# Performance work log

Hardware: AMD Instinct MI355X
Metric: run time of the kernel (lower is better)

The kernel has to match this reference:

```python
import jax, jax.numpy as jnp
from jax import lax
import numpy as np

D_MODEL = 1024
BATCH = 8
SEQ = 4096
DEPTH = 4

GRID_W = 64
CTX_LEN = 256
N_AB = (DEPTH + 1) // 2
N_C = DEPTH // 2
A_HEADS = 8
A_KV_HEADS = 2
A_HEAD_DIM = 64
A_WIDTH = A_HEADS * A_HEAD_DIM
A_KV_WIDTH = A_KV_HEADS * A_HEAD_DIM
WINDOW = 128
Q_BLOCK = WINDOW
ROPE_BASE = 10000.0
B_WIDTH = D_MODEL // 2
CONV_W = 3
AB_IN_WIDTH = 2 * A_WIDTH + 2 * A_KV_WIDTH + 4 * B_WIDTH
AB_OUT_WIDTH = A_WIDTH + B_WIDTH
C_HEADS = 8
C_KEY_DIM = 128
C_VAL_DIM = D_MODEL // C_HEADS
C_F_WIDTH = C_HEADS * C_KEY_DIM
C_I_WIDTH = C_HEADS * C_VAL_DIM
C_IN_WIDTH = 3 * C_F_WIDTH + 2 * C_I_WIDTH
CHUNK = 32
DEEPNORM_ALPHA = (2 * DEPTH) ** 0.25
DEEPNORM_BETA = (8 * DEPTH) ** -0.25
LN_EPS = 1e-5
RMS_EPS = 1e-6


def split_cols(p, widths):
    idx = [int(v) for v in np.cumsum(widths)[:-1]]
    return jnp.split(p, idx, axis=-1)


def layer_norm(x, g, b):
    xf = x.astype(jnp.float32)
    mu = xf.mean(-1, keepdims=True)
    var = jnp.square(xf - mu).mean(-1, keepdims=True)
    return ((xf - mu) * lax.rsqrt(var + LN_EPS) * g + b).astype(x.dtype)


def modulate(h, shift, scale):
    return h * (1 + scale) + shift


def rope_1d(x, pos):
    half = x.shape[-1] // 2
    freqs = ROPE_BASE ** (-jnp.arange(half, dtype=jnp.float32) / half)
    ang = pos.astype(jnp.float32)[:, None] * freqs[None, :]
    cos = jnp.cos(ang)[:, None, :].astype(x.dtype)
    sin = jnp.sin(ang)[:, None, :].astype(x.dtype)
    x1, x2 = x[..., :half], x[..., half:]
    return jnp.concatenate([x1 * cos - x2 * sin, x1 * sin + x2 * cos], axis=-1)


def axial_rope(x, row, col):
    half = x.shape[-1] // 2
    return jnp.concatenate([rope_1d(x[..., :half], row), rope_1d(x[..., half:], col)], axis=-1)


def heads(t, n_heads):
    return t.reshape(t.shape[0], t.shape[1], n_heads, A_HEAD_DIM)


def short_conv(u, w):
    pad = CONV_W // 2
    L = u.shape[1]
    up = jnp.pad(u, ((0, 0), (pad, pad), (0, 0)))
    y = up[:, 0:L] * w[0]
    for j in range(1, CONV_W):
        y = y + up[:, j:j + L] * w[j]
    return y


def window_attention(q, k, v, kc, vc, sink):
    B, L = q.shape[:2]
    n_blk = L // Q_BLOCK
    G = A_HEADS // A_KV_HEADS
    scale = A_HEAD_DIM ** -0.5
    lc = kc.shape[1]
    span = Q_BLOCK + 2 * WINDOW
    qb = q.reshape(B, n_blk, Q_BLOCK, A_KV_HEADS, G, A_HEAD_DIM).swapaxes(0, 1)
    kp = jnp.pad(k, ((0, 0), (WINDOW, WINDOW), (0, 0), (0, 0)))
    vp = jnp.pad(v, ((0, 0), (WINDOW, WINDOW), (0, 0), (0, 0)))
    rel = jnp.arange(span)[None, :] - WINDOW - jnp.arange(Q_BLOCK)[:, None]
    in_win = jnp.abs(rel) <= WINDOW
    sink_l = jnp.broadcast_to(sink.astype(jnp.float32).reshape(1, A_KV_HEADS, G, 1, 1),
                              (B, A_KV_HEADS, G, Q_BLOCK, 1))

    def one_block(args):
        n, q_n = args
        start = n * Q_BLOCK
        k_n = lax.dynamic_slice_in_dim(kp, start, span, axis=1)
        v_n = lax.dynamic_slice_in_dim(vp, start, span, axis=1)
        key_pos = start - WINDOW + jnp.arange(span)
        valid = in_win & ((key_pos >= 0) & (key_pos < L))[None, :]
        s_loc = jnp.einsum('bikgd,bjkd->bkgij', q_n, k_n).astype(jnp.float32) * scale
        s_loc = jnp.where(valid, s_loc, -jnp.inf)
        s_ctx = jnp.einsum('bikgd,bjkd->bkgij', q_n, kc).astype(jnp.float32) * scale
        p = jax.nn.softmax(jnp.concatenate([sink_l, s_ctx, s_loc], axis=-1), axis=-1).astype(v.dtype)
        return (jnp.einsum('bkgij,bjkd->bikgd', p[..., 1:1 + lc], vc)
                + jnp.einsum('bkgij,bjkd->bikgd', p[..., 1 + lc:], v_n))

    out = lax.map(one_block, (jnp.arange(n_blk), qb))
    return out.swapaxes(0, 1).reshape(B, L, A_WIDTH)


def context_attention(qc, kc, vc, sink):
    B, lc = qc.shape[:2]
    G = A_HEADS // A_KV_HEADS
    q = qc.reshape(B, lc, A_KV_HEADS, G, A_HEAD_DIM)
    s = jnp.einsum('bikgd,bjkd->bkgij', q, kc).astype(jnp.float32) * (A_HEAD_DIM ** -0.5)
    sink_l = jnp.broadcast_to(sink.astype(jnp.float32).reshape(1, A_KV_HEADS, G, 1, 1),
                              (B, A_KV_HEADS, G, lc, 1))
    p = jax.nn.softmax(jnp.concatenate([sink_l, s], axis=-1), axis=-1).astype(vc.dtype)
    return jnp.einsum('bkgij,bjkd->bikgd', p[..., 1:], vc).reshape(B, lc, A_WIDTH)


def ab_layer(x, xc, mod, mod_c, w_in, w_out, sink, conv_w, ln_g, ln_b, row, col, ctx_out):
    shift, scale, gate = jnp.split(mod, 3, axis=-1)
    shift_c, scale_c, gate_c = jnp.split(mod_c, 3, axis=-1)
    widths = (A_WIDTH, A_KV_WIDTH, A_KV_WIDTH, A_WIDTH, B_WIDTH, B_WIDTH, B_WIDTH, B_WIDTH)
    q, k, v, g_a, xb, b_g, c_g, g_b = split_cols(modulate(x, shift, scale) @ w_in, widths)
    hc = modulate(xc, shift_c, scale_c)
    if ctx_out:
        qc, kc, vc, g_ac, xbc, b_gc, c_gc, g_bc = split_cols(hc @ w_in, widths)
    else:
        kc, vc = split_cols(hc @ w_in[:, A_WIDTH:A_WIDTH + 2 * A_KV_WIDTH], (A_KV_WIDTH, A_KV_WIDTH))
    kc, vc = heads(kc, A_KV_HEADS), heads(vc, A_KV_HEADS)
    q = axial_rope(heads(q, A_HEADS), row, col)
    k = axial_rope(heads(k, A_KV_HEADS), row, col)
    o_a = window_attention(q, k, heads(v, A_KV_HEADS), kc, vc, sink)
    o_b = b_g * short_conv(c_g * xb, conv_w)
    y = jnp.concatenate([o_a * jax.nn.silu(g_a), o_b * jax.nn.silu(g_b)], axis=-1) @ w_out
    x_new = layer_norm(DEEPNORM_ALPHA * x + gate * y, ln_g, ln_b)
    if not ctx_out:
        return x_new, None
    o_ac = context_attention(heads(qc, A_HEADS), kc, vc, sink)
    o_bc = b_gc * short_conv(c_gc * xbc, conv_w)
    yc = jnp.concatenate([o_ac * jax.nn.silu(g_ac), o_bc * jax.nn.silu(g_bc)], axis=-1) @ w_out
    xc_new = layer_norm(DEEPNORM_ALPHA * xc + gate_c * yc, ln_g, ln_b)
    return x_new, xc_new


def to_heads(t, d):
    B, L, _ = t.shape
    return t.reshape(B, L, -1, d).transpose(0, 2, 1, 3).astype(jnp.float32)


def forget_terms(z, lb):
    lb = jnp.clip(lb.astype(jnp.float32), 0.0, 1.0).reshape(C_HEADS, 1, C_KEY_DIM)
    log_f = jnp.logaddexp(jnp.log(lb), jnp.log1p(-lb) + jax.nn.log_sigmoid(z))
    k = (1 - lb) * jax.nn.sigmoid(-z)
    return k, log_f


def hgrn2_scan(q, k, v, log_f, s0, with_outputs):
    B, H, L, dk = k.shape
    n = L // CHUNK
    chunks = lambda t: t.reshape(B, H, n, CHUNK, t.shape[-1])
    to_scan = lambda t: jnp.moveaxis(t, 2, 0)
    k, v, log_f = chunks(k), chunks(v), chunks(log_f)
    b = jnp.cumsum(log_f, axis=3)
    b_last = b[:, :, :, -1:, :]
    k_state = k * jnp.exp(b_last - b)
    decay = jnp.exp(b_last[:, :, :, 0, :])
    if with_outputs:
        q = chunks(q)
        q_inter = q * jnp.exp(b)
        tri = jnp.tril(jnp.ones((CHUNK, CHUNK), dtype=bool))[:, :, None]

        def step(s, xs):
            q_n, k_n, v_n, b_n, qi_n, ks_n, d_n = xs
            o_inter = jnp.einsum('bhcd,bhde->bhce', qi_n, s)
            diff = b_n[:, :, :, None, :] - b_n[:, :, None, :, :]
            w = jnp.exp(jnp.where(tri, diff, -jnp.inf))
            scores = jnp.einsum('bhcd,bhsd,bhcsd->bhcs', q_n, k_n, w)
            o_n = o_inter + jnp.einsum('bhcs,bhse->bhce', scores, v_n)
            return d_n[..., None] * s + jnp.einsum('bhcd,bhce->bhde', ks_n, v_n), o_n

        s_final, o = lax.scan(step, s0, (to_scan(q), to_scan(k), to_scan(v), to_scan(b),
                                         to_scan(q_inter), to_scan(k_state), to_scan(decay)))
        o = jnp.moveaxis(o, 0, 2).reshape(B, H, L, v.shape[-1])
        return o, s_final

    def step_state(s, xs):
        k_n, v_n, d_n = xs
        return d_n[..., None] * s + jnp.einsum('bhcd,bhce->bhde', k_n, v_n), None

    s_final, _ = lax.scan(step_state, s0, (to_scan(k_state), to_scan(v), to_scan(decay)))
    return None, s_final


def hgrn2_direction(q, i, z, lb, qc, ic, zc, ctx_out, reverse):
    flip = (lambda t: jnp.flip(t, axis=2)) if reverse else (lambda t: t)
    B = i.shape[0]
    kc, lfc = forget_terms(zc, lb)
    s0 = jnp.zeros((B, C_HEADS, C_KEY_DIM, C_VAL_DIM), jnp.float32)
    oc, s_ctx = hgrn2_scan(flip(qc) if ctx_out else None, flip(kc), flip(ic), flip(lfc), s0, ctx_out)
    k, lf = forget_terms(z, lb)
    o, _ = hgrn2_scan(flip(q), flip(k), flip(i), flip(lf), s_ctx, True)
    return flip(o), (flip(oc) if ctx_out else None)


def hgrn2_readout(o, g, g_norm, w_out):
    on = o * lax.rsqrt(jnp.mean(o * o, axis=-1, keepdims=True) + RMS_EPS) * g_norm
    B, H, L, dv = on.shape
    return (on.transpose(0, 2, 1, 3).reshape(B, L, H * dv).astype(g.dtype) * jax.nn.silu(g)) @ w_out


def c_layer(x, xc, mod, mod_c, w_in, w_out, lb_f, lb_b, g_norm, ln_g, ln_b, ctx_out):
    shift, scale, gate = jnp.split(mod, 3, axis=-1)
    shift_c, scale_c, gate_c = jnp.split(mod_c, 3, axis=-1)
    widths = (C_F_WIDTH, C_F_WIDTH, C_F_WIDTH, C_I_WIDTH, C_I_WIDTH)
    q, zf, zb, i, g = split_cols(modulate(x, shift, scale) @ w_in, widths)
    hc = modulate(xc, shift_c, scale_c)
    if ctx_out:
        qc, zfc, zbc, ic, gc = split_cols(hc @ w_in, widths)
        qc = jax.nn.silu(to_heads(qc, C_KEY_DIM)) * (C_KEY_DIM ** -0.5)
    else:
        zfc, zbc, ic = split_cols(hc @ w_in[:, C_F_WIDTH:3 * C_F_WIDTH + C_I_WIDTH],
                                  (C_F_WIDTH, C_F_WIDTH, C_I_WIDTH))
        qc = None
    q = jax.nn.silu(to_heads(q, C_KEY_DIM)) * (C_KEY_DIM ** -0.5)
    i, zf, zb = to_heads(i, C_VAL_DIM), to_heads(zf, C_KEY_DIM), to_heads(zb, C_KEY_DIM)
    ic, zfc, zbc = to_heads(ic, C_VAL_DIM), to_heads(zfc, C_KEY_DIM), to_heads(zbc, C_KEY_DIM)
    o_f, oc_f = hgrn2_direction(q, i, zf, lb_f, qc, ic, zfc, ctx_out, reverse=False)
    o_b, oc_b = hgrn2_direction(q, i, zb, lb_b, qc, ic, zbc, ctx_out, reverse=True)
    y = hgrn2_readout(o_f + o_b, g, g_norm, w_out)
    x_new = layer_norm(DEEPNORM_ALPHA * x + gate * y, ln_g, ln_b)
    if not ctx_out:
        return x_new, None
    yc = hgrn2_readout(oc_f + oc_b, gc, g_norm, w_out)
    xc_new = layer_norm(DEEPNORM_ALPHA * xc + gate_c * yc, ln_g, ln_b)
    return x_new, xc_new


def setup_inputs(seed: int = 0) -> dict:
    key = jax.random.key(seed)
    ks = jax.random.split(key, 16)
    nrm = lambda k, shape, s: jax.random.normal(k, shape, jnp.float32) * s
    ab_col_scale = jnp.concatenate([
        jnp.ones((A_WIDTH + A_KV_WIDTH,), jnp.float32),
        jnp.full((A_KV_WIDTH,), DEEPNORM_BETA, jnp.float32),
# ... rest of the reference not shown
```

## Files before the change

### kernel.hip

```cpp
#include <hip/hip_runtime.h>
#include <hip/hip_cooperative_groups.h>
#include <cstdio>
#include <cstdint>
namespace cg = cooperative_groups;
namespace pg8 {
#define PG8_LAS __attribute__((address_space(3)))
typedef unsigned short bf16_t;
typedef short bf16x8 __attribute__((ext_vector_type(8)));
typedef float f32x4 __attribute__((ext_vector_type(4)));
typedef unsigned u32x4 __attribute__((ext_vector_type(4)));
constexpr int BM = 256, BK = 64, HALF = 128, HTB = HALF * BK * 2  , STAGE_BYTES = 8 * HTB, NXCD = 8, WGM = 8;

__host__ __device__ __forceinline__ int lds_byte(int r, int c) { const int st = (r >> 4) * 2 + (c >> 5), rr = r & 15, cc = c & 31, ob = rr * 64 + cc * 2; return st * 1024 + (ob ^ (((ob >> 9) & 1) << 5)); }
__host__ __device__ __forceinline__ void stage_rc(int b, int& R, int& C) { const int st = b / 1024, sb = b % 1024, swz = sb ^ (((sb >> 9) & 1) << 5); R = (st >> 1) * 16 + swz / 64; C = (st & 1) * 32 + (swz % 64) / 2; }
__host__ __device__ __forceinline__ int perm32(int rho) { const int n = rho >> 4, i = rho & 15; return 8 * (i >> 2) + 4 * n + (i & 3); }

struct Unit { int pm, pn; };
struct Gemm { const bf16_t* A; const bf16_t* Bt; int M, N, K; };

struct StaticOrder {
    int nM, nN, nwg, G, c;
    __host__ __device__ void init(int M, int N, int G_, int c_) { nM = M / BM; nN = N / BM; nwg = nM * nN; G = G_; c = c_; }
    __host__ __device__ bool next(int i, Unit& u) const {
        const long L = (long)i * G + c; if (L >= nwg) return false;
// ... 95 lines not shown
            }
        }
        if constexpr (ALIGN_EPI) { if (wr == 0) PG8_BAR; }
        if constexpr (!Epi::AFTER_DRAIN) { E(acc, cur, wr, wc, fr, fq); S.done(cur); }
        if (!has_next) break;
#pragma unroll
        for (int a = 0; a < 2; ++a)
#pragma unroll
            for (int b = 0; b < 2; ++b)
#pragma unroll
                for (int m = 0; m < 4; ++m)
#pragma unroll
                    for (int n = 0; n < 2; ++n) acc[a][b][m][n] = (f32x4){0.f, 0.f, 0.f, 0.f};
        cur = nxt; cA = nA; cB = nB; ++ui;
        if constexpr (ALIGN_EPI) { if (wr == 1) PG8_BAR; }
    }
    PG8_WAIT_V(0);
    if constexpr (!ALIGN_EPI) { if (wr == 0) PG8_BAR; }
    PG8_BAR;
    if constexpr (Epi::AFTER_DRAIN) { E.fused(acc, cur, wr, wc, fr, fq, lds, wid, lane); S.done(cur); }
#undef PG8_SA
#undef PG8_SB
#undef PG8_STAGE
#undef PG8_LDA
#undef PG8_LDB
#undef PG8_MMA
#undef PG8_WAIT_V
#undef PG8_WAIT_L
#undef PG8_BAR
#undef PG8_SCHED
}
}

#ifndef PG8_SP2
#define PG8_SP2 true
#endif
#ifndef PG8_ALIGN
#define PG8_ALIGN true
#endif

constexpr int DM = 1024, NB = 8, SEQ = 4096, CTXL = 256, DEPTH = 4;
constexpr int MLAT = NB * SEQ, MCTX = NB * CTXL, MTOT = MLAT + MCTX;
constexpr int NAB = 3328, NCC = 5120;
constexpr float LN_EPS = 1e-5f, RMS_EPS = 1e-6f;
constexpr float DN_ALPHA = 1.681792830507429f;
constexpr float QSCALE = 0.125f * 1.4426950408889634f;
constexpr float LOG2E = 1.4426950408889634f;
constexpr int NWAVES = 8, NTHR = 512;

constexpr size_t MiB = 1u << 20;
constexpr size_t WS_WINAB = 1 * MiB, WS_WOUTAB = 14 * MiB, WS_WINC = 18 * MiB, WS_WOUTC = 38 * MiB;
constexpr size_t WS_MOD = 42 * MiB, WS_LB = 42 * MiB + 512 * 1024, WS_ROPE = 42 * MiB + 640 * 1024;
constexpr size_t WS_XC = 44 * MiB;
constexpr size_t WS_HU = 52 * MiB;
constexpr size_t WS_PROJ = 120 * MiB;
constexpr size_t WS_END = 460 * MiB;
constexpr int LDS_BYTES = 147456;

#define LAS __attribute__((address_space(3)))
typedef unsigned short bf16_t;
typedef short bf16x8 __attribute__((ext_vector_type(8)));
typedef float f32x4 __attribute__((ext_vector_type(4)));
typedef float f32x16 __attribute__((ext_vector_type(16)));
typedef unsigned u32x4 __attribute__((ext_vector_type(4)));
typedef unsigned u32x2 __attribute__((ext_vector_type(2)));
typedef float f32x2_t __attribute__((ext_vector_type(2)));
typedef __bf16 bf16x2_t __attribute__((ext_vector_type(2)));
typedef _Float16 f16x2_t __attribute__((ext_vector_type(2)));

__device__ __forceinline__ unsigned pkbf(float lo, float hi) { f32x2_t v = {lo, hi}; bf16x2_t b = __builtin_convertvector(v, bf16x2_t); return __builtin_bit_cast(unsigned, b); }
__device__ __forceinline__ unsigned pkh(float lo, float hi) { f32x2_t v = {lo, hi}; f16x2_t b = __builtin_convertvector(v, f16x2_t); return __builtin_bit_cast(unsigned, b); }
__device__ __forceinline__ unsigned short f2bf1(float f) { return (unsigned short)(pkbf(f, 0.f) & 0xffffu); }
__device__ __forceinline__ float bf2f(unsigned short u) { return __uint_as_float((unsigned)u << 16); }
__device__ __forceinline__ float bflo(unsigned u) { return __uint_as_float(u << 16); }
__device__ __forceinline__ float bfhi(unsigned u) { return __uint_as_float(u & 0xffff0000u); }
__device__ __forceinline__ float h2f(unsigned short u) { return (float)__builtin_bit_cast(_Float16, u); }
__device__ __forceinline__ float silu_f(float x) { return x / (1.f + __expf(-x)); }
__device__ __forceinline__ float wave_sum(float v) {
#pragma unroll
    for (int o = 1; o < 64; o <<= 1) v += __shfl_xor(v, o);
    return v;
}

struct EpiAB {
    static constexpr bool PERM = false, AFTER_DRAIN = false;
    bf16_t* P; const float* rope;
    __device__ __forceinline__ void operator()(const pg8::f32x4 (&acc)[2][2][4][2], const pg8::Unit& u, int wr, int wc, int fr, int fq) const {
        const int row0 = u.pm * 256 + wr * 64 + fr;
        const int col0 = u.pn * 256 + wc * 32 + 4 * fq;
        const bool latent = u.pm < (MLAT / 256);
        const bool any_rope = latent && (u.pn <= 2);
#pragma unroll
        for (int ai = 0; ai < 2; ++ai)
#pragma unroll
            for (int m = 0; m < 4; ++m) {
                const int row = row0 + ai * 128 + m * 16;
                f32x4 cs0 = {1.f, 0.f, 1.f, 0.f}, cs1 = {1.f, 0.f, 1.f, 0.f};
                if (any_rope) {
                    const int t = row & (SEQ - 1); const int pos = (wc & 1) ? (t & 63) : (t >> 6);
                    const float* rp = rope + (pos * 16 + 4 * fq) * 2;
                    cs0 = *(const f32x4*)rp; cs1 = *(const f32x4*)(rp + 4);
                }
                bf16_t* rowp = P + (size_t)row * NAB + col0;
#pragma unroll
                for (int bj = 0; bj < 2; ++bj) {
                    const int colbase = u.pn * 256 + bj * 128;
                    f32x4 a = acc[ai][bj][m][0], b = acc[ai][bj][m][1];
                    if (latent && colbase < 640) {
                        f32x4 o1, o2;
                        o1[0] = a[0] * cs0[0] - b[0] * cs0[1]; o2[0] = a[0] * cs0[1] + b[0] * cs0[0];
                        o1[1] = a[1] * cs0[2] - b[1] * cs0[3]; o2[1] = a[1] * cs0[3] + b[1] * cs0[2];
                        o1[2] = a[2] * cs1[0] - b[2] * cs1[1]; o2[2] = a[2] * cs1[1] + b[2] * cs1[0];
                        o1[3] = a[3] * cs1[2] - b[3] * cs1[3]; o2[3] = a[3] * cs1[3] + b[3] * cs1[2];
                        a = o1; b = o2;
                    }
                    if (colbase < 512) { a = a * QSCALE; b = b * QSCALE; }
                    u32x2 w0, w1; w0.x = pkbf(a[0], a[1]); w0.y = pkbf(a[2], a[3]); w1.x = pkbf(b[0], b[1]); w1.y = pkbf(b[2], b[3]);
                    *(u32x2*)(rowp + bj * 128) = w0; *(u32x2*)(rowp + bj * 128 + 16) = w1;
                }
            }
    }
};
struct EpiC {
    static constexpr bool PERM = false, AFTER_DRAIN = false;
    bf16_t* P;
    __device__ __forceinline__ void operator()(const pg8::f32x4 (&acc)[2][2][4][2], const pg8::Unit& u, int wr, int wc, int fr, int fq) const {
        const int row0 = u.pm * 256 + wr * 64 + fr;
        const int col0 = u.pn * 256 + wc * 32 + 4 * fq;
        const int type = u.pn >> 2;
#pragma unroll
        for (int ai = 0; ai < 2; ++ai)
#pragma unroll
            for (int m = 0; m < 4; ++m) {
                bf16_t* rowp = P + (size_t)(row0 + ai * 128 + m * 16) * NCC + col0;
#pragma unroll
                for (int bj = 0; bj < 2; ++bj)
#pragma unroll
                    for (int n = 0; n < 2; ++n) {
                        f32x4 v = acc[ai][bj][m][n]; u32x2 w;
                        if (type == 0) {
#pragma unroll
                            for (int j = 0; j < 4; ++j) v[j] = silu_f(v[j]) * 0.08838834764831845f;
                            w.x = pkbf(v[0], v[1]); w.y = pkbf(v[2], v[3]);
                        } else if (type == 1 || type == 2) { w.x = pkh(v[0], v[1]); w.y = pkh(v[2], v[3]); }
                        else { w.x = pkbf(v[0], v[1]); w.y = pkbf(v[2], v[3]); }
                        *(u32x2*)(rowp + bj * 128 + n * 16) = w;
                    }
            }
    }
};
struct EpiOut {
    static constexpr bool PERM = false, AFTER_DRAIN = false;
    const float* xlat; const float* xctx; const float* gate; float* V;
    __device__ __forceinline__ void operator()(const pg8::f32x4 (&acc)[2][2][4][2], const pg8::Unit& u, int wr, int wc, int fr, int fq) const {
        const int row0 = u.pm * 256 + wr * 64 + fr;
        const int col0 = u.pn * 256 + wc * 32 + 4 * fq;
        const bool latent = u.pm < (MLAT / 256);
        const int mr = latent ? (u.pm >> 4) : 8;
        f32x4 g4[2][2];
#pragma unroll
        for (int bj = 0; bj < 2; ++bj)
#pragma unroll
            for (int n = 0; n < 2; ++n) g4[bj][n] = *(const f32x4*)(gate + (size_t)mr * 3072 + col0 + bj * 128 + n * 16);
#pragma unroll
        for (int ai = 0; ai < 2; ++ai)
#pragma unroll
            for (int m = 0; m < 4; ++m) {
                const int row = row0 + ai * 128 + m * 16;
                const float* xr = (latent ? xlat + (size_t)row * DM : xctx + (size_t)(row - MLAT) * DM) + col0;
                float* vr = V + (size_t)row * DM + col0;
#pragma unroll
                for (int bj = 0; bj < 2; ++bj)
#pragma unroll
                    for (int n = 0; n < 2; ++n) {
                        const f32x4 x4 = *(const f32x4*)(xr + bj * 128 + n * 16);
                        *(f32x4*)(vr + bj * 128 + n * 16) = x4 * DN_ALPHA + g4[bj][n] * acc[ai][bj][m][n];
                    }
            }
    }
};

__device__ __forceinline__ unsigned f2bf_bits(float f) { unsigned u = __builtin_bit_cast(unsigned, f); return (u + 0x7fffu + ((u >> 16) & 1u)) >> 16; }
__device__ __forceinline__ unsigned pk2(float lo, float hi) { return f2bf_bits(lo) | (f2bf_bits(hi) << 16); }
__device__ __forceinline__ void transpose_item(const float* W, int K, int N, bf16_t* WT, LAS float* scr, int item, int lane) {
    const int nblk = N / 32, kb = item / nblk, nb = item % nblk, k0 = 64 * kb, n0 = 32 * nb;
#pragma unroll 8
    for (int i = 0; i < 32; ++i) { const int kk = 2 * i + (lane >> 5); scr[kk * 33 + (lane & 31)] = W[(size_t)(k0 + kk) * N + n0 + (lane & 31)]; }
    asm volatile("s_waitcnt lgkmcnt(0)" ::: "memory");
    const int c = lane & 7;
#pragma unroll
    for (int j = 0; j < 4; ++j) { const int n = (lane >> 3) + 8 * j; const LAS float* s = scr + (8 * c) * 33 + n;
        u32x4 o; o.x = pk2(s[0 * 33], s[1 * 33]); o.y = pk2(s[2 * 33], s[3 * 33]); o.z = pk2(s[4 * 33], s[5 * 33]); o.w = pk2(s[6 * 33], s[7 * 33]);
        *(u32x4*)(WT + (size_t)(n0 + n) * K + k0 + 8 * c) = o; }
    asm volatile("s_waitcnt lgkmcnt(0)" ::: "memory");
}

struct Args {
    const float* x; const float* c; const float* ctx; const float* c_ctx; const float* w_ada; const float* b_ada; const float* ln_g; const float* ln_b;
    const float* w_in_ab; const float* w_out_ab; const float* sink_ab; const float* conv_ab; const float* w_in_c; const float* w_out_c; const float* lb_c; const float* gnorm_c;
    float* out; unsigned char* ws;
};

__device__ __forceinline__ void prologue_a(const Args& a, LAS unsigned char* lds, int tid, int bid, int G) {
    const int lane = tid & 63, wid = tid >> 6;
    float* mod = (float*)(a.ws + WS_MOD);
    for (int item = bid; item < 192; item += G) {
        const int l = item / 48, cgp = item % 48, col = cgp * 64 + lane;
        LAS float* s = (LAS float*)lds;
        for (int i = tid; i < 9 * 1024; i += NTHR) { const int r = i >> 10, k = i & 1023; const float cv = r < 8 ? a.c[r * 1024 + k] : a.c_ctx[k]; s[i] = silu_f(cv); }
        __syncthreads();
        const float* W = a.w_ada + (size_t)l * 1024 * 3072 + col;
        float acc[9];
#pragma unroll
        for (int r = 0; r < 9; ++r) acc[r] = 0.f;
        const int kbeg = wid * 128;
#pragma unroll 2
        for (int k = kbeg; k < kbeg + 128; k += 4) {
            const float w0 = W[(size_t)k * 3072], w1 = W[(size_t)(k + 1) * 3072], w2 = W[(size_t)(k + 2) * 3072], w3 = W[(size_t)(k + 3) * 3072];
#pragma unroll
            for (int r = 0; r < 9; ++r) { const f32x4 sv = *(const LAS f32x4*)(s + r * 1024 + k); acc[r] += sv[0] * w0 + sv[1] * w1 + sv[2] * w2 + sv[3] * w3; }
        }
        LAS float* red = (LAS float*)(lds + 40960);
#pragma unroll
        for (int r = 0; r < 9; ++r) red[(wid * 9 + r) * 64 + lane] = acc[r];
        __syncthreads();
        for (int t = tid; t < 576; t += NTHR) {
            const int r = t >> 6, cc = t & 63; float sum = 0.f;
#pragma unroll
            for (int w = 0; w < 8; ++w) sum += red[(w * 9 + r) * 64 + cc];
            mod[((size_t)l * 9 + r) * 3072 + cgp * 64 + cc] = sum + a.b_ada[l * 3072 + cgp * 64 + cc];
        }
        __syncthreads();
    }
    if (bid == G - 1) {
        float* lbv = (float*)(a.ws + WS_LB);
        for (int i = tid; i < 2048; i += NTHR) { const int d = i >> 10, cch = i & 1023; const float l0 = a.lb_c[(d * 2 + 0) * 1024 + cch], l1 = a.lb_c[(d * 2 + 1) * 1024 + cch];
            lbv[(d * 2 + 0) * 1024 + cch] = 0.f; lbv[(d * 2 + 1) * 1024 + cch] = 1.f / (1.f + __expf(l0 - l1)); }
// ... 124 lines not shown
            for (int r = 0; r < 16; ++r) mx = fmaxf(mx, s1[r]);
            mx = fmaxf(mx, __shfl_xor(mx, 32));
            const float mnew = fmaxf(mrun, mx), alpha = __builtin_amdgcn_exp2f(mrun - mnew);
            mrun = mnew;
            float ls = 0.f;
#pragma unroll
            for (int r = 0; r < 16; ++r) { s0[r] = __builtin_amdgcn_exp2f(s0[r] - mnew); s1[r] = __builtin_amdgcn_exp2f(s1[r] - mnew); ls += s0[r] + s1[r]; }
            lrun = lrun * alpha + ls;
#pragma unroll
            for (int r = 0; r < 16; ++r) { o0[r] *= alpha; o1[r] *= alpha; }
#pragma unroll
            for (int sub = 0; sub < 2; ++sub)
#pragma unroll
                for (int st = 0; st < 2; ++st) {
                    u32x4 pw;
                    if (sub == 0) { pw.x = pkbf(s0[8 * st + 0], s0[8 * st + 1]); pw.y = pkbf(s0[8 * st + 2], s0[8 * st + 3]); pw.z = pkbf(s0[8 * st + 4], s0[8 * st + 5]); pw.w = pkbf(s0[8 * st + 6], s0[8 * st + 7]); }
                    else          { pw.x = pkbf(s1[8 * st + 0], s1[8 * st + 1]); pw.y = pkbf(s1[8 * st + 2], s1[8 * st + 3]); pw.z = pkbf(s1[8 * st + 4], s1[8 * st + 5]); pw.w = pkbf(s1[8 * st + 6], s1[8 * st + 7]); }
                    const bf16x8 pb = __builtin_bit_cast(bf16x8, pw);
                    const int kc = 32 * sub + 16 * st + 4 * hi;
                    {
                        const LAS bf16_t* vp = Vt + (buf * 64 + q32) * AT_VP + kc;
                        u32x4 aw; const u32x2 lo = *(const LAS u32x2*)vp, hh = *(const LAS u32x2*)(vp + 8); aw.x = lo.x; aw.y = lo.y; aw.z = hh.x; aw.w = hh.y;
                        o0 = __builtin_amdgcn_mfma_f32_32x32x16_bf16(__builtin_bit_cast(bf16x8, aw), pb, o0, 0, 0, 0);
                    }
                    {
                        const LAS bf16_t* vp = Vt + (buf * 64 + 32 + q32) * AT_VP + kc;
                        u32x4 aw; const u32x2 lo = *(const LAS u32x2*)vp, hh = *(const LAS u32x2*)(vp + 8); aw.x = lo.x; aw.y = lo.y; aw.z = hh.x; aw.w = hh.y;
                        o1 = __builtin_amdgcn_mfma_f32_32x32x16_bf16(__builtin_bit_cast(bf16x8, aw), pb, o1, 0, 0, 0);
                    }
                }
            if (i + 1 < nt) AT_STORE(buf ^ 1);
            __syncthreads();
        }
#undef AT_LOAD
#undef AT_STORE
        const float linv = 1.f / (lrun + __shfl_xor(lrun, 32));
#pragma unroll
        for (int r = 0; r < 16; ++r) { Os[q32 * AT_OP + crow(r, hi)] = o0[r] * linv; Os[q32 * AT_OP + 32 + crow(r, hi)] = o1[r] * linv; }
        asm volatile("s_waitcnt lgkmcnt(0)" ::: "memory");
#pragma unroll
        for (int it = 0; it < 4; ++it) {
            const int qq = it * 8 + (lane >> 3), ch = lane & 7;
            const f32x4 x0 = *(const LAS f32x4*)(Os + qq * AT_OP + ch * 8), x1 = *(const LAS f32x4*)(Os + qq * AT_OP + ch * 8 + 4);
            const size_t row = (size_t)(qrow0 + qq);
            const u32x4 gw = *(const u32x4*)(P + row * NAB + 768 + h * 64 + ch * 8);
            u32x4 w;
            w.x = pkbf(x0[0] * silu_f(bflo(gw.x)), x0[1] * silu_f(bfhi(gw.x))); w.y = pkbf(x0[2] * silu_f(bflo(gw.y)), x0[3] * silu_f(bfhi(gw.y)));
            w.z = pkbf(x1[0] * silu_f(bflo(gw.z)), x1[1] * silu_f(bfhi(gw.z))); w.w = pkbf(x1[2] * silu_f(bflo(gw.w)), x1[3] * silu_f(bfhi(gw.w)));
            *(u32x4*)(U + row * DM + h * 64 + ch * 8) = w;
        }
        asm volatile("s_waitcnt lgkmcnt(0)" ::: "memory");
    }
}
__device__ __forceinline__ void conv_phase(const bf16_t* __restrict__ P, const float* __restrict__ cw, bf16_t* __restrict__ U, int tid, int bid, int G) {
    const long total = (long)MTOT * 64;
    for (long idx = (long)bid * NTHR + tid; idx < total; idx += (long)G * NTHR) {
        const int ch = (int)(idx & 63); const int m = (int)(idx >> 6);
        int t, L; if (m < MLAT) { t = m & (SEQ - 1); L = SEQ; } else { t = (m - MLAT) & (CTXL - 1); L = CTXL; }
        const bf16_t* pr = P + (size_t)m * NAB + ch * 8;
        const u32x4 xb1 = *(const u32x4*)(pr + 1280), cg1 = *(const u32x4*)(pr + 2304), bg = *(const u32x4*)(pr + 1792), gb = *(const u32x4*)(pr + 2816);
        u32x4 xb0 = {0u, 0u, 0u, 0u}, cg0 = {0u, 0u, 0u, 0u}, xb2 = {0u, 0u, 0u, 0u}, cg2 = {0u, 0u, 0u, 0u};
        if (t > 0) { xb0 = *(const u32x4*)(pr - NAB + 1280); cg0 = *(const u32x4*)(pr - NAB + 2304); }
        if (t < L - 1) { xb2 = *(const u32x4*)(pr + NAB + 1280); cg2 = *(const u32x4*)(pr + NAB + 2304); }
        const float* w0 = cw + ch * 8; const float* w1 = cw + 512 + ch * 8; const float* w2 = cw + 1024 + ch * 8;
        const f32x4 w0a = *(const f32x4*)w0, w0b = *(const f32x4*)(w0 + 4), w1a = *(const f32x4*)w1, w1b = *(const f32x4*)(w1 + 4), w2a = *(const f32x4*)w2, w2b = *(const f32x4*)(w2 + 4);
        float o[8];
#define CV(j, XB0, CG0, XB1, CG1, XB2, CG2, BG, GB, W0, W1, W2, LOHI) { const float y = W0 * (LOHI(XB0) * LOHI(CG0)) + W1 * (LOHI(XB1) * LOHI(CG1)) + W2 * (LOHI(XB2) * LOHI(CG2)); o[j] = LOHI(BG) * y * silu_f(LOHI(GB)); }
        CV(0, xb0.x, cg0.x, xb1.x, cg1.x, xb2.x, cg2.x, bg.x, gb.x, w0a[0], w1a[0], w2a[0], bflo)
        CV(1, xb0.x, cg0.x, xb1.x, cg1.x, xb2.x, cg2.x, bg.x, gb.x, w0a[1], w1a[1], w2a[1], bfhi)
        CV(2, xb0.y, cg0.y, xb1.y, cg1.y, xb2.y, cg2.y, bg.y, gb.y, w0a[2], w1a[2], w2a[2], bflo)
        CV(3, xb0.y, cg0.y, xb1.y, cg1.y, xb2.y, cg2.y, bg.y, gb.y, w0a[3], w1a[3], w2a[3], bfhi)
        CV(4, xb0.z, cg0.z, xb1.z, cg1.z, xb2.z, cg2.z, bg.z, gb.z, w0b[0], w1b[0], w2b[0], bflo)
        CV(5, xb0.z, cg0.z, xb1.z, cg1.z, xb2.z, cg2.z, bg.z, gb.z, w0b[1], w1b[1], w2b[1], bfhi)
        CV(6, xb0.w, cg0.w, xb1.w, cg1.w, xb2.w, cg2.w, bg.w, gb.w, w0b[2], w1b[2], w2b[2], bflo)
        CV(7, xb0.w, cg0.w, xb1.w, cg1.w, xb2.w, cg2.w, bg.w, gb.w, w0b[3], w1b[3], w2b[3], bfhi)
#undef CV
        u32x4 w; w.x = pkbf(o[0], o[1]); w.y = pkbf(o[2], o[3]); w.z = pkbf(o[4], o[5]); w.w = pkbf(o[6], o[7]);
        *(u32x4*)(U + (size_t)m * DM + 512 + ch * 8) = w;
    }
}
constexpr int SC_QP = 136, SC_TP = 40;
constexpr int SC_QI = 0, SC_QA = SC_QI + 32 * SC_QP * 2, SC_KA = SC_QA + 32 * SC_QP * 2, SC_KST = SC_KA + 32 * SC_QP * 2, SC_VT = SC_KST + 128 * SC_TP * 2,
              SC_PM = SC_VT + 128 * SC_TP * 2, SC_DEC = SC_PM + 32 * SC_TP * 2, SC_BUF = SC_DEC + 512;
__device__ __forceinline__ void scan_phase(LAS unsigned char* lds, bf16_t* P, const float* __restrict__ lbv, int tid, int bid, int G) {
    const int lane = tid & 63, w = tid >> 6, d16 = lane & 15, quad = lane >> 4;
    for (int item = bid; item < 128; item += G) {
        const int dir = item & 1, bh = item >> 1, b = bh >> 3, h = bh & 7;
        const int d = 16 * w + d16;
        const float lb = lbv[dir * 2048 + h * 128 + d], omlb = 1.f - lb;
        const int zcol = (dir ? 2048 : 1024) + h * 128, qcol = h * 128, icol = 3072 + h * 128;
        f32x4 S[8];
#pragma unroll
        for (int i = 0; i < 8; ++i) S[i] = (f32x4){0.f, 0.f, 0.f, 0.f};
        unsigned short zr[8], qr[8]; u32x4 vreg;
        const int vp = tid >> 4, vch = tid & 15;
#define SC_ROWBASE(n) ((n) < 8 ? MLAT + b * CTXL + (dir ? 224 - 32 * (n) : 32 * (n)) : b * SEQ + (dir ? 4064 - 32 * ((n) - 8) : 32 * ((n) - 8)))
#define SC_LOAD(n) do { const int rb_ = SC_ROWBASE(n); \
            _Pragma("unroll") for (int i = 0; i < 8; ++i) { const int c_ = 8 * quad + i; const bf16_t* rp_ = P + (size_t)(rb_ + (dir ? 31 - c_ : c_)) * NCC; zr[i] = rp_[zcol + d]; qr[i] = rp_[qcol + d]; } \
            vreg = *(const u32x4*)(P + (size_t)(rb_ + vp) * NCC + icol + vch * 8); } while (0)
        SC_LOAD(0);
        for (int n = 0; n < 136; ++n) {
            LAS unsigned char* B = lds + (n & 1) * SC_BUF;
            LAS bf16_t* QI = (LAS bf16_t*)(B + SC_QI); LAS bf16_t* QA = (LAS bf16_t*)(B + SC_QA); LAS bf16_t* KA = (LAS bf16_t*)(B + SC_KA);
            LAS bf16_t* KST = (LAS bf16_t*)(B + SC_KST); LAS bf16_t* VT = (LAS bf16_t*)(B + SC_VT); LAS bf16_t* PM = (LAS bf16_t*)(B + SC_PM); LAS float* DEC = (LAS float*)(B + SC_DEC);
            const int rb = SC_ROWBASE(n);
            {
                float lf[8], kk[8];
#pragma unroll
                for (int i = 0; i < 8; ++i) {
                    const float z = h2f(zr[i]); const float e = __expf(-fabsf(z)); const float r1 = 1.f / (1.f + e);
                    const float sg = z >= 0.f ? r1 : e * r1, sgm = z >= 0.f ? e * r1 : r1;
                    lf[i] = __logf(lb + omlb * sg); kk[i] = omlb * sgm;
                }
                float cs[8]; float run = 0.f;
#pragma unroll
                for (int i = 0; i < 8; ++i) { run += lf[i]; cs[i] = run; }
                const float t0 = __shfl(run, d16), t1 = __shfl(run, d16 + 16), t2 = __shfl(run, d16 + 32), t3 = __shfl(run, d16 + 48);
                const float off = (quad > 0 ? t0 : 0.f) + (quad > 1 ? t1 : 0.f) + (quad > 2 ? t2 : 0.f);
                const float blast = (t0 + t1) + (t2 + t3), bref = t0 + t1;
                unsigned ksw[4];
#pragma unroll
                for (int i = 0; i < 8; i += 2) {
                    float ksv[2];
#pragma unroll
                    for (int jj = 0; jj < 2; ++jj) {
                        const int ii = i + jj; const float bi = cs[ii] + off; const float qv = bf2f(qr[ii]); const int c = 8 * quad + ii;
                        QI[c * SC_QP + d] = f2bf1(qv * __expf(bi)); QA[c * SC_QP + d] = f2bf1(qv * __expf(bi - bref)); KA[c * SC_QP + d] = f2bf1(kk[ii] * __expf(bref - bi));
                        ksv[jj] = kk[ii] * __expf(blast - bi);
                    }
                    ksw[i >> 1] = pkbf(ksv[0], ksv[1]);
                }
                *(LAS u32x4*)(KST + d * SC_TP + 8 * quad) = (u32x4){ksw[0], ksw[1], ksw[2], ksw[3]};
                if (quad == 0) DEC[d] = __expf(blast);
                const int cv = dir ? 31 - vp : vp;
                LAS bf16_t* vd = VT + (vch * 8) * SC_TP + cv;
                vd[0 * SC_TP] = (bf16_t)(vreg.x & 0xffffu); vd[1 * SC_TP] = (bf16_t)(vreg.x >> 16); vd[2 * SC_TP] = (bf16_t)(vreg.y & 0xffffu); vd[3 * SC_TP] = (bf16_t)(vreg.y >> 16);
                vd[4 * SC_TP] = (bf16_t)(vreg.z & 0xffffu); vd[5 * SC_TP] = (bf16_t)(vreg.z >> 16); vd[6 * SC_TP] = (bf16_t)(vreg.w & 0xffffu); vd[7 * SC_TP] = (bf16_t)(vreg.w >> 16);
            }
            if (n + 1 < 136) SC_LOAD(n + 1);
            __syncthreads();
            if (w < 4) {
                const int ct = w >> 1, st = w & 1;
                f32x4 sc = {0.f, 0.f, 0.f, 0.f};
                if (st <= ct) {
#pragma unroll
                    for (int k4 = 0; k4 < 4; ++k4) {
                        const bf16x8 av = *(const LAS bf16x8*)(QA + (16 * ct + d16) * SC_QP + 32 * k4 + 8 * quad);
                        const bf16x8 bv = *(const LAS bf16x8*)(KA + (16 * st + d16) * SC_QP + 32 * k4 + 8 * quad);
                        sc = __builtin_amdgcn_mfma_f32_16x16x32_bf16(av, bv, sc, 0, 0, 0);
                    }
                }
#pragma unroll
                for (int r = 0; r < 4; ++r) { const int cc = 16 * ct + 4 * quad + r, ss = 16 * st + d16; PM[cc * SC_TP + ss] = f2bf1(ss <= cc ? sc[r] : 0.f); }
            }
            f32x4 O0 = {0.f, 0.f, 0.f, 0.f}, O1 = {0.f, 0.f, 0.f, 0.f};
#pragma unroll
            for (int k4 = 0; k4 < 4; ++k4) {
                u32x4 bw; bw.x = pkbf(S[2 * k4][0], S[2 * k4][1]); bw.y = pkbf(S[2 * k4][2], S[2 * k4][3]); bw.z = pkbf(S[2 * k4 + 1][0], S[2 * k4 + 1][1]); bw.w = pkbf(S[2 * k4 + 1][2], S[2 * k4 + 1][3]);
                const bf16x8 bv = __builtin_bit_cast(bf16x8, bw);
                {
                    const LAS bf16_t* ap = QI + d16 * SC_QP + 32 * k4 + 4 * quad;
                    u32x4 aw; const u32x2 lo = *(const LAS u32x2*)ap, hh = *(const LAS u32x2*)(ap + 16); aw.x = lo.x; aw.y = lo.y; aw.z = hh.x; aw.w = hh.y;
                    O0 = __builtin_amdgcn_mfma_f32_16x16x32_bf16(__builtin_bit_cast(bf16x8, aw), bv, O0, 0, 0, 0);
                }
                {
                    const LAS bf16_t* ap = QI + (16 + d16) * SC_QP + 32 * k4 + 4 * quad;
                    u32x4 aw; const u32x2 lo = *(const LAS u32x2*)ap, hh = *(const LAS u32x2*)(ap + 16); aw.x = lo.x; aw.y = lo.y; aw.z = hh.x; aw.w = hh.y;
                    O1 = __builtin_amdgcn_mfma_f32_16x16x32_bf16(__builtin_bit_cast(bf16x8, aw), bv, O1, 0, 0, 0);
                }
            }
            __syncthreads();
            const bf16x8 vB = *(const LAS bf16x8*)(VT + (16 * w + d16) * SC_TP + 8 * quad);
            O0 = __builtin_amdgcn_mfma_f32_16x16x32_bf16(*(const LAS bf16x8*)(PM + d16 * SC_TP + 8 * quad), vB, O0, 0, 0, 0);
            O1 = __builtin_amdgcn_mfma_f32_16x16x32_bf16(*(const LAS bf16x8*)(PM + (16 + d16) * SC_TP + 8 * quad), vB, O1, 0, 0, 0);
#pragma unroll
            for (int r = 0; r < 4; ++r) {
                const int c0 = 4 * quad + r, c1 = 16 + c0;
                P[(size_t)(rb + (dir ? 31 - c0 : c0)) * NCC + zcol + 16 * w + d16] = f2bf1(O0[r]);
                P[(size_t)(rb + (dir ? 31 - c1 : c1)) * NCC + zcol + 16 * w + d16] = f2bf1(O1[r]);
            }
#pragma unroll
            for (int dt = 0; dt < 8; ++dt) {
                const f32x4 dc = *(const LAS f32x4*)(DEC + 16 * dt + 4 * quad);
                const bf16x8 kA = *(const LAS bf16x8*)(KST + (16 * dt + d16) * SC_TP + 8 * quad);
                S[dt] = __builtin_amdgcn_mfma_f32_16x16x32_bf16(kA, vB, S[dt] * dc, 0, 0, 0);
            }
        }
#undef SC_LOAD
#undef SC_ROWBASE
        __syncthreads();
    }
}
__device__ __forceinline__ void readout_phase(const bf16_t* __restrict__ P, const float* __restrict__ gn, bf16_t* __restrict__ U, int mrows, int tid, int bid, int G) {
    const long total = (long)mrows * 128;
    for (long idx = (long)bid * NTHR + tid; idx < total; idx += (long)G * NTHR) {
        const int ch = (int)(idx & 15), h = (int)((idx >> 4) & 7); const int m = (int)(idx >> 7);
        const bf16_t* pr = P + (size_t)m * NCC + h * 128 + ch * 8;
        const u32x4 of = *(const u32x4*)(pr + 1024), ob = *(const u32x4*)(pr + 2048), gg = *(const u32x4*)(pr + 4096);
        float o[8];
        o[0] = bflo(of.x) + bflo(ob.x); o[1] = bfhi(of.x) + bfhi(ob.x); o[2] = bflo(of.y) + bflo(ob.y); o[3] = bfhi(of.y) + bfhi(ob.y);
        o[4] = bflo(of.z) + bflo(ob.z); o[5] = bfhi(of.z) + bfhi(ob.z); o[6] = bflo(of.w) + bflo(ob.w); o[7] = bfhi(of.w) + bfhi(ob.w);
        float ss = 0.f;
#pragma unroll
        for (int j = 0; j < 8; ++j) ss += o[j] * o[j];
        ss += __shfl_xor(ss, 1); ss += __shfl_xor(ss, 2); ss += __shfl_xor(ss, 4); ss += __shfl_xor(ss, 8);
        const float rs = 1.f / sqrtf(ss * (1.f / 128.f) + RMS_EPS);
        const f32x4 g0 = *(const f32x4*)(gn + ch * 8), g1 = *(const f32x4*)(gn + ch * 8 + 4);
        u32x4 wv;
        wv.x = pkbf(o[0] * rs * g0[0] * silu_f(bflo(gg.x)), o[1] * rs * g0[1] * silu_f(bfhi(gg.x)));
        wv.y = pkbf(o[2] * rs * g0[2] * silu_f(bflo(gg.y)), o[3] * rs * g0[3] * silu_f(bfhi(gg.y)));
        wv.z = pkbf(o[4] * rs * g1[0] * silu_f(bflo(gg.z)), o[5] * rs * g1[1] * silu_f(bfhi(gg.z)));
        wv.w = pkbf(o[6] * rs * g1[2] * silu_f(bflo(gg.w)), o[7] * rs * g1[3] * silu_f(bfhi(gg.w)));
        *(u32x4*)(U + (size_t)m * DM + h * 128 + ch * 8) = wv;
    }
}

__global__ void __launch_bounds__(NTHR, 2) fwd_megakernel(Args a) {
    extern __shared__ __attribute__((aligned(16))) unsigned char lds_raw[];
    LAS unsigned char* lds = (LAS unsigned char*)lds_raw;
    cg::grid_group grid = cg::this_grid();
    const int tid0 = threadIdx.x, bid = blockIdx.x, G = gridDim.x;
#define FRESH_TID() int tid = tid0; asm volatile("" : "+v"(tid))
    bf16_t* HU = (bf16_t*)(a.ws + WS_HU);
    bf16_t* PROJ = (bf16_t*)(a.ws + WS_PROJ);
    float* VPRE = (float*)(a.ws + WS_PROJ);
    const float* mod = (const float*)(a.ws + WS_MOD);
    { FRESH_TID(); prologue_a(a, lds, tid, bid, G); }
    grid.sync();
    { FRESH_TID(); prologue_b(a, tid, bid, G); }
    grid.sync();
#pragma nounroll
    for (int l = 0; l < DEPTH; ++l) {
        const int j = l >> 1;
        const int mrows = (l == DEPTH - 1) ? MLAT : MTOT;
        if ((l & 1) == 0) {
            { pg8::Gemm g{HU, (const bf16_t*)(a.ws + WS_WINAB) + (size_t)j * NAB * DM, MTOT, NAB, DM}; pg8::StaticOrder S; S.init(MTOT, NAB, G, bid);
              EpiAB E{PROJ, (const float*)(a.ws + WS_ROPE)};
              pg8::gemm_phase<EpiAB, pg8::StaticOrder, PG8_ALIGN, PG8_SP2>(lds, g, S, E); }
            grid.sync();
            { FRESH_TID(); attn_phase(lds, PROJ, a.sink_ab + j * 8, HU, tid, bid, G); }
            { FRESH_TID(); conv_phase(PROJ, a.conv_ab + j * 3 * 512, HU, tid, bid, G); }
            grid.sync();
        } else {
            { pg8::Gemm g{HU, (const bf16_t*)(a.ws + WS_WINC) + (size_t)j * NCC * DM, MTOT, NCC, DM}; pg8::StaticOrder S; S.init(MTOT, NCC, G, bid);
              EpiC E{PROJ};
              pg8::gemm_phase<EpiC, pg8::StaticOrder, PG8_ALIGN, PG8_SP2>(lds, g, S, E); }
            grid.sync();
            { FRESH_TID(); scan_phase(lds, PROJ, (const float*)(a.ws + WS_LB) + j * 1024, tid, bid, G); }
            grid.sync();
            { FRESH_TID(); readout_phase(PROJ, a.gnorm_c + j * 128, HU, mrows, tid, bid, G); }
            grid.sync();
        }
        { const bf16_t* wo = (l & 1) ? (const bf16_t*)(a.ws + WS_WOUTC) + (size_t)j * DM * DM : (const bf16_t*)(a.ws + WS_WOUTAB) + (size_t)j * DM * DM;
          pg8::Gemm g{HU, wo, mrows, DM, DM}; pg8::StaticOrder S; S.init(mrows, DM, G, bid);
          EpiOut E{l == 0 ? a.x : a.out, l == 0 ? a.ctx : (const float*)(a.ws + WS_XC), mod + (size_t)l * 9 * 3072 + 2048, VPRE};
          pg8::gemm_phase<EpiOut, pg8::StaticOrder, PG8_ALIGN, PG8_SP2>(lds, g, S, E); }
        grid.sync();
        { FRESH_TID(); ln_phase(a, l, mrows, tid, bid, G); }
        if (l < DEPTH - 1) grid.sync();
    }
}

extern "C" void kernel_launch(void* const* d_in, const int* in_sizes, int n_in, void* d_out, int out_size, void* d_ws, size_t ws_size, hipStream_t stream) {
    static int grid_blocks = 0;
    if (grid_blocks == 0) {
        if (n_in != 16 || ws_size < WS_END) { fprintf(stderr, "kernel_launch: unexpected n_in %d / ws_size %zu\n", n_in, ws_size); grid_blocks = -1; return; }
        int dev = 0, cus = 0, per_cu = 0;
        hipGetDevice(&dev);
        hipDeviceGetAttribute(&cus, hipDeviceAttributeMultiprocessorCount, dev);
        if (hipFuncSetAttribute((const void*)fwd_megakernel, hipFuncAttributeMaxDynamicSharedMemorySize, LDS_BYTES) != hipSuccess) { fprintf(stderr, "kernel_launch: hipFuncSetAttribute failed\n"); grid_blocks = -1; return; }
        if (hipOccupancyMaxActiveBlocksPerMultiprocessor(&per_cu, (const void*)fwd_megakernel, NTHR, LDS_BYTES) != hipSuccess || per_cu < 1) { fprintf(stderr, "kernel_launch: occupancy query gave %d\n", per_cu); per_cu = 1; }
        (void)hipGetLastError();
        grid_blocks = cus * per_cu;
        fprintf(stderr, "kernel_launch: cus %d per_cu %d grid %d ws %zu\n", cus, per_cu, grid_blocks, ws_size);
    }
    if (grid_blocks < 0) return;
    Args a{};
    a.x = (const float*)d_in[0]; a.c = (const float*)d_in[1]; a.ctx = (const float*)d_in[2]; a.c_ctx = (const float*)d_in[3]; a.w_ada = (const float*)d_in[4]; a.b_ada = (const float*)d_in[5];
    a.ln_g = (const float*)d_in[6]; a.ln_b = (const float*)d_in[7]; a.w_in_ab = (const float*)d_in[8]; a.w_out_ab = (const float*)d_in[9]; a.sink_ab = (const float*)d_in[10]; a.conv_ab = (const float*)d_in[11];
    a.w_in_c = (const float*)d_in[12]; a.w_out_c = (const float*)d_in[13]; a.lb_c = (const float*)d_in[14]; a.gnorm_c = (const float*)d_in[15];
    a.out = (float*)d_out; a.ws = (unsigned char*)d_ws;
    void* args[] = {&a};
    hipError_t e = hipLaunchCooperativeKernel((const void*)fwd_megakernel, dim3(grid_blocks), dim3(NTHR), args, LDS_BYTES, stream);
    if (e != hipSuccess) fprintf(stderr, "kernel_launch: cooperative launch failed: %s (grid %d)\n", hipGetErrorString(e), grid_blocks);
}
```

Baseline: 4.153 ms.

## Replace cooperative grid.sync with hierarchical per-XCD atomic barrier

Swaps most grid-wide cooperative-group syncs for a custom two-level barrier: workgroups first arrive on a per-XCD counter, then one representative per XCD arrives on a top-level counter, with timeout-guarded spinning. The goal is to cut the cost of the many grid barriers in the megakernel by keeping most atomic traffic local to each XCD. It needs a memset of the workspace before every launch, includes timeout escape paths that could silently drop synchronisation, and also recomputes wave indices inside the epilogues via readfirstlane to lower register pressure. Probe hooks for doubled attention and scan phases are added behind ifdefs.

```diff
diff --git a/kernel.hip b/kernel.hip
--- a/kernel.hip
+++ b/kernel.hip
@@ -201,10 +201,80 @@
     return v;
 }
 
+#define XB_TMO      128
+#define XB_XCNT(j)  (256  + 64 * (j))
+#define XB_XSUB(j)  (1280 + 64 * (j))
+#define XB_XGEN(j)  (2304 + 64 * (j))
+#define XB_TOP      3328
+#define XB_TOPGEN   3392
+#define XCD_BAR_WORDS 3456
+#define XB_SPIN_CAP (1u << 18)
+
+__device__ __forceinline__ unsigned xb_ld(unsigned* p)              { return __hip_atomic_load(p, __ATOMIC_RELAXED, __HIP_MEMORY_SCOPE_AGENT); }
+__device__ __forceinline__ unsigned xb_add(unsigned* p, unsigned v) { return __hip_atomic_fetch_add(p, v, __ATOMIC_RELAXED, __HIP_MEMORY_SCOPE_AGENT); }
+__device__ __forceinline__ unsigned xb_xcc_id() { return (unsigned)__builtin_amdgcn_s_getreg((3 << 11) | 20) & 0xFu; }
+#define XB_SPIN(cond, bar) do { unsigned _sp = 0; while (cond) { __builtin_amdgcn_s_sleep(1); \
+    if ((++_sp & 255u) == 0u) { if (xb_ld(&(bar)[XB_TMO])) break; if (_sp > XB_SPIN_CAP) { atomicAdd(&(bar)[XB_TMO], 1u); break; } } } } while (0)
+
+struct XcdBarrier {
+    unsigned* bar; unsigned x;
+    volatile LAS unsigned* st;
+};
+
+__device__ __forceinline__ XcdBarrier xcd_barrier_post(unsigned* bar, volatile LAS unsigned* st) {
+    XcdBarrier b; b.bar = bar; b.x = xb_xcc_id(); b.st = st;
+    if (threadIdx.x == 0) (void)xb_add(&bar[XB_XCNT(b.x)], 1u);
+    return b;
+}
+__device__ __forceinline__ void xcd_barrier_complete(unsigned* bar, unsigned x, unsigned& nloc, unsigned& nx) {
+    const unsigned G = gridDim.x * gridDim.y * gridDim.z;
+    unsigned sum, cnt, mine, sp = 0u;
+    for (;;) {
+        sum = 0u; cnt = 0u; mine = 0u;
+#pragma unroll
+        for (unsigned j = 0; j < 16; ++j) { const unsigned c = xb_ld(&bar[XB_XCNT(j)]); sum += c; cnt += (c > 0u) ? 1u : 0u; mine = (j == x) ? c : mine; }
+        if (sum == G) break;
+        __builtin_amdgcn_s_sleep(1);
+        if ((++sp & 255u) == 0u) { if (xb_ld(&bar[XB_TMO])) break; if (sp > XB_SPIN_CAP) { atomicAdd(&bar[XB_TMO], 1u); break; } }
+    }
+    nloc = mine > 0u ? mine : 1u; nx = cnt > 0u ? cnt : 1u;
+}
+
+__device__ __forceinline__ void xcd_barrier(const XcdBarrier& b) {
+    asm volatile("s_waitcnt vmcnt(0)" ::: "memory");
+    __syncthreads();
+    if (threadIdx.x == 0) {
+        unsigned* bar = b.bar;
+        __builtin_amdgcn_s_waitcnt(0);
+        unsigned nloc = b.st[0], nx = b.st[1];
+        if (nloc == 0u) { xcd_barrier_complete(bar, b.x, nloc, nx); b.st[0] = nloc; b.st[1] = nx; }
+        const unsigned old = xb_add(&bar[XB_XSUB(b.x)], 1u);
+        const unsigned gen = old / nloc;
+        if (old + 1u == (gen + 1u) * nloc) {
+            __builtin_amdgcn_fence(__ATOMIC_RELEASE, "agent");
+            asm volatile("s_waitcnt vmcnt(0)" ::: "memory");
+            const unsigned og = xb_add(&bar[XB_TOP], 1u);
+            const unsigned tg = og / nx;
+            if (og + 1u == (tg + 1u) * nx) xb_add(&bar[XB_TOPGEN], 1u);
+            else XB_SPIN(xb_ld(&bar[XB_TOPGEN]) == tg, bar);
+            __builtin_amdgcn_fence(__ATOMIC_ACQUIRE, "agent");
+            xb_add(&bar[XB_XGEN(b.x)], 1u);
+            asm volatile("s_waitcnt vmcnt(0)" ::: "memory");
+        } else {
+            XB_SPIN(xb_ld(&bar[XB_XGEN(b.x)]) == gen, bar);
+            __builtin_amdgcn_fence(__ATOMIC_ACQUIRE, "agent");
+            asm volatile("s_waitcnt vmcnt(0)" ::: "memory");
+        }
+    }
+    __syncthreads();
+}
+
 struct EpiAB {
     static constexpr bool PERM = false, AFTER_DRAIN = false;
     bf16_t* P; const float* rope;
-    __device__ __forceinline__ void operator()(const pg8::f32x4 (&acc)[2][2][4][2], const pg8::Unit& u, int wr, int wc, int fr, int fq) const {
+    __device__ __forceinline__ void operator()(const pg8::f32x4 (&acc)[2][2][4][2], const pg8::Unit& u, int wr_, int wc_, int fr_, int fq_) const {
+        int t_ = threadIdx.x; asm volatile("" : "+v"(t_));
+        const int wid_ = __builtin_amdgcn_readfirstlane(t_ >> 6), wr = wid_ >> 2, wc = wid_ & 3, fr = t_ & 15, fq = (t_ >> 4) & 3;
         const int row0 = u.pm * 256 + wr * 64 + fr;
         const int col0 = u.pn * 256 + wc * 32 + 4 * fq;
         const bool latent = u.pm < (MLAT / 256);
@@ -237,13 +307,16 @@
                     u32x2 w0, w1; w0.x = pkbf(a[0], a[1]); w0.y = pkbf(a[2], a[3]); w1.x = pkbf(b[0], b[1]); w1.y = pkbf(b[2], b[3]);
                     *(u32x2*)(rowp + bj * 128) = w0; *(u32x2*)(rowp + bj * 128 + 16) = w1;
                 }
+                asm volatile("" ::: "memory");
             }
     }
 };
 struct EpiC {
     static constexpr bool PERM = false, AFTER_DRAIN = false;
     bf16_t* P;
-    __device__ __forceinline__ void operator()(const pg8::f32x4 (&acc)[2][2][4][2], const pg8::Unit& u, int wr, int wc, int fr, int fq) const {
+    __device__ __forceinline__ void operator()(const pg8::f32x4 (&acc)[2][2][4][2], const pg8::Unit& u, int wr_, int wc_, int fr_, int fq_) const {
+        int t_ = threadIdx.x; asm volatile("" : "+v"(t_));
+        const int wid_ = __builtin_amdgcn_readfirstlane(t_ >> 6), wr = wid_ >> 2, wc = wid_ & 3, fr = t_ & 15, fq = (t_ >> 4) & 3;
         const int row0 = u.pm * 256 + wr * 64 + fr;
         const int col0 = u.pn * 256 + wc * 32 + 4 * fq;
         const int type = u.pn >> 2;
@@ -271,7 +344,9 @@
 struct EpiOut {
     static constexpr bool PERM = false, AFTER_DRAIN = false;
     const float* xlat; const float* xctx; const float* gate; float* V;
-    __device__ __forceinline__ void operator()(const pg8::f32x4 (&acc)[2][2][4][2], const pg8::Unit& u, int wr, int wc, int fr, int fq) const {
+    __device__ __forceinline__ void operator()(const pg8::f32x4 (&acc)[2][2][4][2], const pg8::Unit& u, int wr_, int wc_, int fr_, int fq_) const {
+        int t_ = threadIdx.x; asm volatile("" : "+v"(t_));
+        const int wid_ = __builtin_amdgcn_readfirstlane(t_ >> 6), wr = wid_ >> 2, wc = wid_ & 3, fr = t_ & 15, fq = (t_ >> 4) & 3;
         const int row0 = u.pm * 256 + wr * 64 + fr;
         const int col0 = u.pn * 256 + wc * 32 + 4 * fq;
         const bool latent = u.pm < (MLAT / 256);
@@ -562,7 +637,7 @@
 constexpr int SC_QP = 136, SC_TP = 40;
 constexpr int SC_QI = 0, SC_QA = SC_QI + 32 * SC_QP * 2, SC_KA = SC_QA + 32 * SC_QP * 2, SC_KST = SC_KA + 32 * SC_QP * 2, SC_VT = SC_KST + 128 * SC_TP * 2,
               SC_PM = SC_VT + 128 * SC_TP * 2, SC_DEC = SC_PM + 32 * SC_TP * 2, SC_BUF = SC_DEC + 512;
-__device__ __forceinline__ void scan_phase(LAS unsigned char* lds, bf16_t* P, const float* __restrict__ lbv, int tid, int bid, int G) {
+__device__ __forceinline__ void scan_phase(LAS unsigned char* lds, bf16_t* P, const float* __restrict__ lbv, int tid, int bid, int G, bool store_o) {
     const int lane = tid & 63, w = tid >> 6, d16 = lane & 15, quad = lane >> 4;
     for (int item = bid; item < 128; item += G) {
         const int dir = item & 1, bh = item >> 1, b = bh >> 3, h = bh & 7;
@@ -653,6 +728,7 @@
             const bf16x8 vB = *(const LAS bf16x8*)(VT + (16 * w + d16) * SC_TP + 8 * quad);
             O0 = __builtin_amdgcn_mfma_f32_16x16x32_bf16(*(const LAS bf16x8*)(PM + d16 * SC_TP + 8 * quad), vB, O0, 0, 0, 0);
             O1 = __builtin_amdgcn_mfma_f32_16x16x32_bf16(*(const LAS bf16x8*)(PM + (16 + d16) * SC_TP + 8 * quad), vB, O1, 0, 0, 0);
+            if (store_o)
 #pragma unroll
             for (int r = 0; r < 4; ++r) {
                 const int c0 = 4 * quad + r, c1 = 16 + c0;
@@ -700,15 +776,20 @@
     LAS unsigned char* lds = (LAS unsigned char*)lds_raw;
     cg::grid_group grid = cg::this_grid();
     const int tid0 = threadIdx.x, bid = blockIdx.x, G = gridDim.x;
+#define XSYNC() do {} while (0)
+#define GSYNC() xcd_barrier(xbar)
 #define FRESH_TID() int tid = tid0; asm volatile("" : "+v"(tid))
+    if (tid0 < 4) ((volatile LAS unsigned*)(lds + 131072 + 256))[tid0] = 0u;
+    __syncthreads();
+    const XcdBarrier xbar = xcd_barrier_post((unsigned*)a.ws, (volatile LAS unsigned*)(lds + 131072 + 256));
     bf16_t* HU = (bf16_t*)(a.ws + WS_HU);
     bf16_t* PROJ = (bf16_t*)(a.ws + WS_PROJ);
     float* VPRE = (float*)(a.ws + WS_PROJ);
     const float* mod = (const float*)(a.ws + WS_MOD);
     { FRESH_TID(); prologue_a(a, lds, tid, bid, G); }
-    grid.sync();
+    grid.sync(); XSYNC();
     { FRESH_TID(); prologue_b(a, tid, bid, G); }
-    grid.sync();
+    GSYNC(); XSYNC();
 #pragma nounroll
     for (int l = 0; l < DEPTH; ++l) {
         const int j = l >> 1;
@@ -717,27 +798,33 @@
             { pg8::Gemm g{HU, (const bf16_t*)(a.ws + WS_WINAB) + (size_t)j * NAB * DM, MTOT, NAB, DM}; pg8::StaticOrder S; S.init(MTOT, NAB, G, bid);
               EpiAB E{PROJ, (const float*)(a.ws + WS_ROPE)};
               pg8::gemm_phase<EpiAB, pg8::StaticOrder, PG8_ALIGN, PG8_SP2>(lds, g, S, E); }
-            grid.sync();
+            GSYNC(); XSYNC();
             { FRESH_TID(); attn_phase(lds, PROJ, a.sink_ab + j * 8, HU, tid, bid, G); }
+#ifdef PROBE_ATTN2
+            { FRESH_TID(); attn_phase(lds, PROJ, a.sink_ab + j * 8, HU, tid, bid, G); }
+#endif
             { FRESH_TID(); conv_phase(PROJ, a.conv_ab + j * 3 * 512, HU, tid, bid, G); }
-            grid.sync();
+            GSYNC(); XSYNC();
         } else {
             { pg8::Gemm g{HU, (const bf16_t*)(a.ws + WS_WINC) + (size_t)j * NCC * DM, MTOT, NCC, DM}; pg8::StaticOrder S; S.init(MTOT, NCC, G, bid);
               EpiC E{PROJ};
               pg8::gemm_phase<EpiC, pg8::StaticOrder, PG8_ALIGN, PG8_SP2>(lds, g, S, E); }
-            grid.sync();
-            { FRESH_TID(); scan_phase(lds, PROJ, (const float*)(a.ws + WS_LB) + j * 1024, tid, bid, G); }
-            grid.sync();
+            GSYNC(); XSYNC();
+            { FRESH_TID(); scan_phase(lds, PROJ, (const float*)(a.ws + WS_LB) + j * 1024, tid, bid, G, a.out != nullptr); }
+#ifdef PROBE_SCAN2
+            { FRESH_TID(); scan_phase(lds, PROJ, (const float*)(a.ws + WS_LB) + j * 1024, tid, bid, G, a.out == nullptr); }
+#endif
+            GSYNC(); XSYNC();
             { FRESH_TID(); readout_phase(PROJ, a.gnorm_c + j * 128, HU, mrows, tid, bid, G); }
-            grid.sync();
+            GSYNC(); XSYNC();
         }
         { const bf16_t* wo = (l & 1) ? (const bf16_t*)(a.ws + WS_WOUTC) + (size_t)j * DM * DM : (const bf16_t*)(a.ws + WS_WOUTAB) + (size_t)j * DM * DM;
           pg8::Gemm g{HU, wo, mrows, DM, DM}; pg8::StaticOrder S; S.init(mrows, DM, G, bid);
           EpiOut E{l == 0 ? a.x : a.out, l == 0 ? a.ctx : (const float*)(a.ws + WS_XC), mod + (size_t)l * 9 * 3072 + 2048, VPRE};
           pg8::gemm_phase<EpiOut, pg8::StaticOrder, PG8_ALIGN, PG8_SP2>(lds, g, S, E); }
-        grid.sync();
+        GSYNC(); XSYNC();
         { FRESH_TID(); ln_phase(a, l, mrows, tid, bid, G); }
-        if (l < DEPTH - 1) grid.sync();
+        if (l < DEPTH - 1) { GSYNC(); XSYNC(); }
     }
 }
 
@@ -760,6 +847,7 @@
     a.ln_g = (const float*)d_in[6]; a.ln_b = (const float*)d_in[7]; a.w_in_ab = (const float*)d_in[8]; a.w_out_ab = (const float*)d_in[9]; a.sink_ab = (const float*)d_in[10]; a.conv_ab = (const float*)d_in[11];
     a.w_in_c = (const float*)d_in[12]; a.w_out_c = (const float*)d_in[13]; a.lb_c = (const float*)d_in[14]; a.gnorm_c = (const float*)d_in[15];
     a.out = (float*)d_out; a.ws = (unsigned char*)d_ws;
+    if (hipMemsetAsync(d_ws, 0, 16384, stream) != hipSuccess) { fprintf(stderr, "kernel_launch: memset failed\n"); return; }
     void* args[] = {&a};
     hipError_t e = hipLaunchCooperativeKernel((const void*)fwd_megakernel, dim3(grid_blocks), dim3(NTHR), args, LDS_BYTES, stream);
     if (e != hipSuccess) fprintf(stderr, "kernel_launch: cooperative launch failed: %s (grid %d)\n", hipGetErrorString(e), grid_blocks);
```

Result: faster. 3.851 ms (-7.3%).
